# Performance work log

Measured on AMD Instinct MI355X. Metric: run time of the kernel, lower is better.

The kernel has to match this reference:

```python
"""Interleaved hybrid streaming-encoder trunk (4 layers).

Layer i uses token mixer (i mod 2): even layers a chunk-causal gMLP spatial
gating unit, odd layers chunked band attention with a learned clipped
relative-position bias. Each layer is pre-RMSNorm + residual, followed by a
pre-RMSNorm SwiGLU FFN + residual. A final RMSNorm closes the trunk.

Inputs:  x (BATCH, SEQ, D_MODEL) float32 plus per-layer parameters.
Output:  (BATCH, SEQ, D_MODEL) float32.
"""
import jax, jax.numpy as jnp
from jax import lax

D_MODEL = 1024
BATCH = 2
SEQ = 8192
DEPTH = 4

CHUNK = 64
N_MIXERS = 2
EPS = 1e-6

SGU_BLOCK = 128
GMLP_HIDDEN = 2 * D_MODEL
SGU_GROUPS = 8
SGU_GROUP_DIM = GMLP_HIDDEN // SGU_GROUPS

N_HEADS = 16
HEAD_DIM = D_MODEL // N_HEADS
LEFT_CHUNKS = 8
BAND = (LEFT_CHUNKS + 1) * CHUNK
REL_MIN = -(CHUNK - 1)
REL_MAX = 128
N_REL = REL_MAX - REL_MIN + 1

D_FF = -(-(8 * D_MODEL) // (3 * 256)) * 256

N_A = (DEPTH + 1) // 2
N_B = DEPTH // 2


def rms_norm(x, g):
    xf = x.astype(jnp.float32)
    y = xf * lax.rsqrt(jnp.mean(xf * xf, axis=-1, keepdims=True) + EPS)
    return (y * g.astype(jnp.float32)).astype(x.dtype)


def gmlp_mixer(h, w_in, v_gain, w_s, b_s, w_out):
    """u * (W_s v + b) with W_s per channel group, block-causal at CHUNK granularity."""
    bsz, seq, _ = h.shape
    uv = jax.nn.gelu(h @ w_in)
    u, v = jnp.split(uv, 2, axis=-1)
    v = rms_norm(v, v_gain)
    nb = seq // SGU_BLOCK
    v = v.reshape(bsz, nb, SGU_BLOCK, SGU_GROUPS, SGU_GROUP_DIM)
    pos = jnp.arange(SGU_BLOCK)
    mask = (pos[None, :] // CHUNK) <= (pos[:, None] // CHUNK)
    w = w_s * mask.astype(w_s.dtype)[None]
    v = jnp.einsum('gpq,bnqgc->bnpgc', w, v) + b_s.T[None, None, :, :, None]
    y = u * v.reshape(bsz, seq, GMLP_HIDDEN)
    return y @ w_out


def chunk_attention(h, w_qkv, rel_bias, w_out):
    """Each CHUNK of queries attends to its own chunk and LEFT_CHUNKS previous chunks."""
    bsz, seq, _ = h.shape
    nc = seq // CHUNK
    qkv = (h @ w_qkv).reshape(bsz, seq, 3, N_HEADS, HEAD_DIM)
    q, k, v = qkv[:, :, 0], qkv[:, :, 1], qkv[:, :, 2]
    pad = LEFT_CHUNKS * CHUNK
    kp = jnp.pad(k, ((0, 0), (pad, 0), (0, 0), (0, 0)))
    vp = jnp.pad(v, ((0, 0), (pad, 0), (0, 0), (0, 0)))
    qi = jnp.arange(CHUNK)[:, None]
    kj = jnp.arange(BAND)[None, :]
    rel_idx = jnp.clip(qi - (kj - pad), REL_MIN, REL_MAX) - REL_MIN
    bias = rel_bias[:, rel_idx].astype(jnp.float32)
    scale = HEAD_DIM ** -0.5

    def one_chunk(c):
        start = c * CHUNK
        qc = lax.dynamic_slice_in_dim(q, start, CHUNK, axis=1)
        kc = lax.dynamic_slice_in_dim(kp, start, BAND, axis=1)
        vc = lax.dynamic_slice_in_dim(vp, start, BAND, axis=1)
        s = jnp.einsum('bqhd,bkhd->bhqk', qc, kc).astype(jnp.float32) * scale + bias
        valid = kj >= pad - start
        s = jnp.where(valid[None, None], s, -jnp.inf)
        p = jax.nn.softmax(s, axis=-1).astype(vc.dtype)
        return jnp.einsum('bhqk,bkhd->bqhd', p, vc)

    o = lax.map(one_chunk, jnp.arange(nc))
    o = jnp.moveaxis(o, 0, 1).reshape(bsz, seq, N_HEADS * HEAD_DIM)
    return o @ w_out


def swiglu(h, w_gate, w_up, w_down):
    return (jax.nn.silu(h @ w_gate) * (h @ w_up)) @ w_down


def setup_inputs(seed: int = 0) -> dict:
    key = jax.random.key(seed)
    ks = jax.random.split(key, 16)
    f32 = jnp.float32

    def nrm(k, shape, scale):
        return jax.random.normal(k, shape, f32) * scale

    return {
        "x": jax.random.normal(ks[0], (BATCH, SEQ, D_MODEL), f32),
        "norm_mix_g": 1.0 + nrm(ks[1], (DEPTH, D_MODEL), 0.05),
        "norm_ffn_g": 1.0 + nrm(ks[2], (DEPTH, D_MODEL), 0.05),
        "final_g": 1.0 + nrm(ks[3], (D_MODEL,), 0.05),
        "a_w_in": nrm(ks[4], (N_A, D_MODEL, 2 * GMLP_HIDDEN), D_MODEL ** -0.5),
        "a_v_gain": 1.0 + nrm(ks[5], (N_A, GMLP_HIDDEN), 0.05),
        "a_w_s": nrm(ks[6], (N_A, SGU_GROUPS, SGU_BLOCK, SGU_BLOCK), 0.5 * SGU_BLOCK ** -0.5),
        "a_b_s": 1.0 + nrm(ks[7], (N_A, SGU_GROUPS, SGU_BLOCK), 0.1),
        "a_w_out": nrm(ks[8], (N_A, GMLP_HIDDEN, D_MODEL), GMLP_HIDDEN ** -0.5),
        "b_w_qkv": nrm(ks[9], (N_B, D_MODEL, 3 * N_HEADS * HEAD_DIM), D_MODEL ** -0.5),
        "b_rel_bias": nrm(ks[10], (N_B, N_HEADS, N_REL), 0.5),
        "b_w_out": nrm(ks[11], (N_B, N_HEADS * HEAD_DIM, D_MODEL), (N_HEADS * HEAD_DIM) ** -0.5),
        "ffn_w_gate": nrm(ks[12], (DEPTH, D_MODEL, D_FF), D_MODEL ** -0.5),
        "ffn_w_up": nrm(ks[13], (DEPTH, D_MODEL, D_FF), D_MODEL ** -0.5),
        "ffn_w_down": nrm(ks[14], (DEPTH, D_FF, D_MODEL), D_FF ** -0.5),
    }


def reference(x, norm_mix_g, norm_ffn_g, final_g, a_w_in, a_v_gain, a_w_s, a_b_s,
              a_w_out, b_w_qkv, b_rel_bias, b_w_out, ffn_w_gate, ffn_w_up, ffn_w_down):
    for i in range(DEPTH):
        j = i // N_MIXERS
        hn = rms_norm(x, norm_mix_g[i])
        if i % N_MIXERS == 0:
            x = x + gmlp_mixer(hn, a_w_in[j], a_v_gain[j], a_w_s[j], a_b_s[j], a_w_out[j])
        else:
            x = x + chunk_attention(hn, b_w_qkv[j], b_rel_bias[j], b_w_out[j])
        hn = rms_norm(x, norm_ffn_g[i])
        x = x + swiglu(hn, ffn_w_gate[i], ffn_w_up[i], ffn_w_down[i])
    return rms_norm(x, final_g)
```

## Files before the change

### kernel.hip

```cpp
#include <hip/hip_runtime.h>
#include <cstdio>
#include <cstdint>
#ifndef PROBE
#define PROBE 0
#endif
namespace pg8 {
#define PG8_LAS __attribute__((address_space(3)))
typedef unsigned short bf16_t;
typedef short bf16x8 __attribute__((ext_vector_type(8)));
typedef float f32x4 __attribute__((ext_vector_type(4)));
typedef unsigned u32x4 __attribute__((ext_vector_type(4)));
constexpr int BM = 256, BK = 64, HALF = 128, HTB = HALF * BK * 2  , STAGE_BYTES = 8 * HTB, NXCD = 8, WGM = 8;

__host__ __device__ __forceinline__ int lds_byte(int r, int c) { const int st = (r >> 4) * 2 + (c >> 5), rr = r & 15, cc = c & 31, ob = rr * 64 + cc * 2; return st * 1024 + (ob ^ (((ob >> 9) & 1) << 5)); }
__host__ __device__ __forceinline__ void stage_rc(int b, int& R, int& C) { const int st = b / 1024, sb = b % 1024, swz = sb ^ (((sb >> 9) & 1) << 5); R = (st >> 1) * 16 + swz / 64; C = (st & 1) * 32 + (swz % 64) / 2; }
__host__ __device__ __forceinline__ int perm32(int rho) { const int n = rho >> 4, i = rho & 15; return 8 * (i >> 2) + 4 * n + (i & 3); }

struct Unit { int pm, pn; };
struct Gemm { const bf16_t* A; const bf16_t* Bt; int M, N, K, lda; };

struct StaticOrder {
    int nM, nN, nwg, G, c;
    __host__ __device__ void init(int M, int N, int G_, int c_) { nM = M / BM; nN = N / BM; nwg = nM * nN; G = G_; c = c_; }
    __host__ __device__ bool next(int i, Unit& u) const {
// ... 194 lines not shown
            const bool last = (t == ntl - 2);
            const int t1 = (t + 1 >= nt) ? t + 1 - nt : t + 1, t2 = (t + 2 >= nt) ? t + 2 - nt : t + 2;
            const char* a1 = cA + (size_t)t1 * kstep;
            const char* a2 = last ? nA : cA + (size_t)t2 * kstep; const char* b2 = last ? nB : cB + (size_t)t2 * kstep;
            const char* a3 = a2 + kstep; const char* b3 = b2 + kstep;
            if (last && has_next) S.a_ready(nxt);
            if constexpr (SP2) {
            PG8_LDB(B0, 0, 0); PG8_LDB(B1, 0, 1); PG8_SCHED; PG8_LDA(At, 0, 0); PG8_STAGE(PG8_SA(1, 1), a1 + hstepA, voffA);
            PG8_WAIT_V(8); PG8_WAIT_L(0); PG8_BAR; PG8_MMA(0, 0, At, B0); PG8_MMA(0, 1, At, B1); PG8_BAR; PG8_SCHED;
            PG8_LDA(At, 0, 1); PG8_STAGE(PG8_SB(0, 0), b2, voffB); PG8_STAGE(PG8_SB(0, 1), b2 + hstep, voffB); PG8_STAGE(PG8_SA(0, 0), a2, voffA);
            PG8_WAIT_V(8); PG8_WAIT_L(0); PG8_BAR; PG8_MMA(1, 0, At, B0); PG8_MMA(1, 1, At, B1); PG8_BAR; PG8_SCHED;
            PG8_LDB(B0, 1, 0); PG8_LDB(B1, 1, 1); PG8_SCHED; PG8_LDA(At, 1, 0); PG8_STAGE(PG8_SA(0, 1), a2 + hstepA, voffA);
            PG8_WAIT_V(8); PG8_WAIT_L(0); PG8_BAR; PG8_MMA(0, 0, At, B0); PG8_MMA(0, 1, At, B1); PG8_BAR; PG8_SCHED;
            PG8_LDA(At, 1, 1); PG8_STAGE(PG8_SB(1, 0), b3, voffB); PG8_STAGE(PG8_SB(1, 1), b3 + hstep, voffB); PG8_STAGE(PG8_SA(1, 0), a3, voffA);
            PG8_WAIT_V(8); PG8_WAIT_L(0); PG8_BAR; PG8_MMA(1, 0, At, B0); PG8_MMA(1, 1, At, B1); PG8_BAR; PG8_SCHED;
            } else {
            PG8_LDB(B0, 0, 0); PG8_SCHED; PG8_LDA(At, 0, 0); PG8_STAGE(PG8_SA(1, 1), a1 + hstepA, voffA);
            PG8_WAIT_L(8); PG8_BAR; PG8_WAIT_L(0); PG8_MMA(0, 0, At, B0); PG8_BAR; PG8_SCHED;
            PG8_LDB(B1, 0, 1); PG8_STAGE(PG8_SB(0, 0), b2, voffB);
            PG8_BAR; PG8_WAIT_L(0); PG8_MMA(0, 1, At, B1); PG8_BAR;
            PG8_LDA(At, 0, 1); PG8_STAGE(PG8_SA(0, 0), a2, voffA);
            PG8_BAR; PG8_WAIT_L(0); PG8_MMA(1, 0, At, B0); PG8_BAR; PG8_SCHED;
            PG8_STAGE(PG8_SB(0, 1), b2 + hstep, voffB);
            PG8_WAIT_V(6); PG8_BAR; PG8_MMA(1, 1, At, B1); PG8_BAR;
            PG8_LDB(B0, 1, 0); PG8_SCHED; PG8_LDA(At, 1, 0); PG8_STAGE(PG8_SA(0, 1), a2 + hstepA, voffA);
            PG8_WAIT_L(8); PG8_BAR; PG8_WAIT_L(0); PG8_MMA(0, 0, At, B0); PG8_BAR; PG8_SCHED;
            PG8_LDB(B1, 1, 1); PG8_STAGE(PG8_SB(1, 0), b3, voffB);
            PG8_BAR; PG8_WAIT_L(0); PG8_MMA(0, 1, At, B1); PG8_BAR;
            PG8_LDA(At, 1, 1); PG8_STAGE(PG8_SA(1, 0), a3, voffA);
            PG8_BAR; PG8_WAIT_L(0); PG8_MMA(1, 0, At, B0); PG8_BAR; PG8_SCHED;
            PG8_STAGE(PG8_SB(1, 1), b3 + hstep, voffB);
            PG8_WAIT_V(6); PG8_BAR; PG8_MMA(1, 1, At, B1); PG8_BAR;
            }
        }
        if constexpr (ALIGN_EPI) { if (wr == 0) PG8_BAR; }
        if constexpr (!Epi::AFTER_DRAIN) { E(acc, cur, wr, wc, fr, fq); if (PROBE == 8 && Epi::PROBE_TWICE) { asm volatile("" ::: "memory"); E(acc, cur, wr, wc, fr, fq); } S.done(cur); }
        if (!has_next) break;
#pragma unroll
        for (int a = 0; a < 2; ++a)
#pragma unroll
            for (int b = 0; b < 2; ++b)
#pragma unroll
                for (int m = 0; m < 4; ++m)
#pragma unroll
                    for (int n = 0; n < 2; ++n) acc[a][b][m][n] = (f32x4){0.f, 0.f, 0.f, 0.f};
        cur = nxt; cA = nA; cB = nB; ++ui;
        if constexpr (ALIGN_EPI) { if (wr == 1) PG8_BAR; }
    }
    PG8_WAIT_V(0);
    if constexpr (!ALIGN_EPI) { if (wr == 0) PG8_BAR; }
    PG8_BAR;
    if constexpr (Epi::AFTER_DRAIN) { E.fused(acc, cur, wr, wc, fr, fq, lds, wid, lane); S.done(cur); }
#undef PG8_SA
#undef PG8_SB
#undef PG8_STAGE
#undef PG8_LDA
#undef PG8_LDB
#undef PG8_MMA
#undef PG8_WAIT_V
#undef PG8_WAIT_L
#undef PG8_BAR
#undef PG8_SCHED
}
}

constexpr int NWAVES = 8;
constexpr int BATCH = 2, SEQ = 8192, D = 1024, DEPTH = 4, M = BATCH * SEQ;
constexpr int GH = 2048, GH2 = 4096, SGU_G = 8, SGU_P = 128, SGU_C = 256;
constexpr int NH = 16, HD = 64, NREL = 192, CHUNK = 64;
constexpr int FF = 2816, FF2 = 5632;
constexpr float EPS = 1e-6f;
constexpr float LOG2E = 1.4426950408889634f;
constexpr float QSCALE = 0.125f * LOG2E;

#ifndef MK_PER_PHASE
#define MK_PER_PHASE 0
#endif
constexpr int N_PHASES = 22;

constexpr size_t MiB = 1u << 20;
constexpr size_t WS_CTL = 0, CTL_ZERO_BYTES = 64 * 1024;
constexpr size_t WS_XSS = 1 * MiB;
constexpr size_t WS_VSS = 2 * MiB;
constexpr size_t WS_W = 4 * MiB;
constexpr size_t WS_XB = 110 * MiB;
constexpr size_t WS_ACT = 142 * MiB;
constexpr size_t WS_END = 270 * MiB;
constexpr size_t WO_IN = 0, WO_AOUT = 8388608, WO_QKV = 12582912, WO_BOUT = 18874368, WO_GU = 20971520, WO_DN = 44040192, WO_END = 55574528;
static_assert(WS_W + WO_END * 2 <= WS_XB && WS_XB + (size_t)M * D * 2 <= WS_ACT && WS_ACT + (size_t)M * GH2 * 2 <= WS_END, "d_ws map");
constexpr int CW_BAR = 1024;

constexpr int RING_OFF = 0, RING_BYTES = 131072;
constexpr int LDSCTL_OFF = RING_BYTES, MISC_OFF = LDSCTL_OFF + 320;
constexpr int LDS_BYTES = 147456;
static_assert(MISC_OFF + 128 <= LDS_BYTES, "LDS map");

#define GAS __attribute__((address_space(1)))
#define LAS __attribute__((address_space(3)))
typedef unsigned short bf16;
typedef unsigned v4u __attribute__((ext_vector_type(4)));
typedef unsigned v2u __attribute__((ext_vector_type(2)));
typedef float f32x4 __attribute__((ext_vector_type(4)));
typedef float f32x16 __attribute__((ext_vector_type(16)));
typedef short bf16x8 __attribute__((ext_vector_type(8)));
typedef short s16x4 __attribute__((ext_vector_type(4)));
typedef GAS unsigned gu32;
#define RLX_AGENT __ATOMIC_RELAXED, __HIP_MEMORY_SCOPE_AGENT
#define LDS_WAIT() asm volatile("s_waitcnt lgkmcnt(0)" ::: "memory")
#define VM_WAIT() asm volatile("s_waitcnt vmcnt(0)" ::: "memory")
__device__ __forceinline__ unsigned pk2(float lo, float hi) { return pg8::cvt_pk_bf16(lo, hi); }
__device__ __forceinline__ float bf_lo(unsigned w) { return __uint_as_float(w << 16); }
__device__ __forceinline__ float bf_hi(unsigned w) { return __uint_as_float(w & 0xffff0000u); }
__device__ __forceinline__ float wave_sum(float v) {
#pragma unroll
    for (int o = 1; o < 64; o <<= 1) v += __shfl_xor(v, o);
    return v;
}
#define XB_TMO      128
#define XB_XCNT(j)  (256  + 64 * (j))
#define XB_XSUB(j)  (1280 + 64 * (j))
#define XB_XGEN(j)  (2304 + 64 * (j))
#define XB_TOP      3328
#define XB_TOPGEN   3392
#define XCD_BAR_WORDS 3456
#define XB_SPIN_CAP (1u << 18)

__device__ __forceinline__ unsigned xb_ld(unsigned* p)              { return __hip_atomic_load(p, __ATOMIC_RELAXED, __HIP_MEMORY_SCOPE_AGENT); }
__device__ __forceinline__ unsigned xb_add(unsigned* p, unsigned v) { return __hip_atomic_fetch_add(p, v, __ATOMIC_RELAXED, __HIP_MEMORY_SCOPE_AGENT); }
__device__ __forceinline__ unsigned xb_xcc_id() { return (unsigned)__builtin_amdgcn_s_getreg((3 << 11) | 20) & 0xFu; }
#define XB_SPIN(cond, bar) do { unsigned _sp = 0; while (cond) { __builtin_amdgcn_s_sleep(1); \
    if ((++_sp & 255u) == 0u) { if (xb_ld(&(bar)[XB_TMO])) break; if (_sp > XB_SPIN_CAP) { atomicAdd(&(bar)[XB_TMO], 1u); break; } } } } while (0)

struct XcdBarrier {
    unsigned* bar; unsigned x;
    volatile LAS unsigned* st;
};

__device__ __forceinline__ XcdBarrier xcd_barrier_post(unsigned* bar, volatile LAS unsigned* st) {
    XcdBarrier b; b.bar = bar; b.x = xb_xcc_id(); b.st = st;
    if (threadIdx.x == 0) (void)xb_add(&bar[XB_XCNT(b.x)], 1u);
    return b;
}
__device__ __forceinline__ void xcd_barrier_complete(unsigned* bar, unsigned x, unsigned& nloc, unsigned& nx) {
    const unsigned G = gridDim.x * gridDim.y * gridDim.z;
    unsigned sum, cnt, mine, sp = 0u;
    for (;;) {
        sum = 0u; cnt = 0u; mine = 0u;
#pragma unroll
        for (unsigned j = 0; j < 16; ++j) { const unsigned c = xb_ld(&bar[XB_XCNT(j)]); sum += c; cnt += (c > 0u) ? 1u : 0u; mine = (j == x) ? c : mine; }
        if (sum == G) break;
        __builtin_amdgcn_s_sleep(1);
        if ((++sp & 255u) == 0u) { if (xb_ld(&bar[XB_TMO])) break; if (sp > XB_SPIN_CAP) { atomicAdd(&bar[XB_TMO], 1u); break; } }
    }
    nloc = mine > 0u ? mine : 1u; nx = cnt > 0u ? cnt : 1u;
}

__device__ __forceinline__ void xcd_barrier(const XcdBarrier& b) {
    asm volatile("s_waitcnt vmcnt(0)" ::: "memory");
    __syncthreads();
    if (threadIdx.x == 0) {
        unsigned* bar = b.bar;
        __builtin_amdgcn_s_waitcnt(0);
        unsigned nloc = b.st[0], nx = b.st[1];
        if (nloc == 0u) { xcd_barrier_complete(bar, b.x, nloc, nx); b.st[0] = nloc; b.st[1] = nx; }
        const unsigned old = xb_add(&bar[XB_XSUB(b.x)], 1u);
        const unsigned gen = old / nloc;
        if (old + 1u == (gen + 1u) * nloc) {
            __builtin_amdgcn_fence(__ATOMIC_RELEASE, "agent");
            asm volatile("s_waitcnt vmcnt(0)" ::: "memory");
            const unsigned og = xb_add(&bar[XB_TOP], 1u);
            const unsigned tg = og / nx;
            if (og + 1u == (tg + 1u) * nx) xb_add(&bar[XB_TOPGEN], 1u);
            else XB_SPIN(xb_ld(&bar[XB_TOPGEN]) == tg, bar);
            __builtin_amdgcn_fence(__ATOMIC_ACQUIRE, "agent");
            xb_add(&bar[XB_XGEN(b.x)], 1u);
            asm volatile("s_waitcnt vmcnt(0)" ::: "memory");
        } else {
            XB_SPIN(xb_ld(&bar[XB_XGEN(b.x)]) == gen, bar);
            __builtin_amdgcn_fence(__ATOMIC_ACQUIRE, "agent");
            asm volatile("s_waitcnt vmcnt(0)" ::: "memory");
        }
    }
    __syncthreads();
}

__device__ __forceinline__ void p0_transpose_item(const float* W, const float* gain, int K, int N, bf16* WT, int drow0, int k0, int n0, LAS unsigned* scr, int lane) {
    const int kp = lane >> 4, n4 = lane & 15;
    f32x4 w[8][2];
    const float* src = W + (size_t)(k0 + 2 * kp) * N + n0 + 4 * n4;
#pragma unroll
    for (int i = 0; i < 8; ++i) { w[i][0] = *(const f32x4*)(src + (size_t)(8 * i) * N); w[i][1] = *(const f32x4*)(src + (size_t)(8 * i + 1) * N); }
    if (gain) {
#pragma unroll
        for (int i = 0; i < 8; ++i) { const float g0 = gain[k0 + 8 * i + 2 * kp], g1 = gain[k0 + 8 * i + 2 * kp + 1]; w[i][0] = w[i][0] * g0; w[i][1] = w[i][1] * g1; }
    }
#pragma unroll
    for (int i = 0; i < 8; ++i)
#pragma unroll
        for (int e = 0; e < 4; ++e) scr[(4 * n4 + e) * 33 + 4 * i + kp] = pk2(w[i][0][e], w[i][1][e]);
    LDS_WAIT(); asm volatile("" ::: "memory");
    const int c = lane & 7;
#pragma unroll
    for (int jn = 0; jn < 8; ++jn) { const int n = (lane >> 3) + 8 * jn; const LAS unsigned* s = scr + n * 33 + 4 * c;
        v4u o; o.x = s[0]; o.y = s[1]; o.z = s[2]; o.w = s[3];
        pg8::store16(WT + (size_t)(drow0 + n) * K + k0 + 8 * c, o); }
    LDS_WAIT(); asm volatile("" ::: "memory");
}
struct Ptrs {
    const float *x, *norm_mix_g, *norm_ffn_g, *final_g, *a_w_in, *a_v_gain, *a_w_s, *a_b_s, *a_w_out, *b_w_qkv, *b_rel_bias, *b_w_out, *ffn_w_gate, *ffn_w_up, *ffn_w_down;
    float* out; bf16* wt; bf16* xb; bf16* act; float* xss; float* vss;
};
__device__ __forceinline__ void p0_prologue(const Ptrs& P, LAS unsigned char* lds, int vcu, int G, int wave, int lane) {
    LAS unsigned* scr = (LAS unsigned*)(lds + RING_OFF + wave * 16384);
    const int gw = vcu * NWAVES + wave, NGW = G * NWAVES;
    constexpr int I_IN = 16 * 64, I_AOUT = 32 * 16, I_QKV = 16 * 48, I_BOUT = 16 * 16, I_GU = 16 * 44, I_DN = 44 * 16;
    constexpr int NITEMS = 2 * I_IN + 2 * I_AOUT + 2 * I_QKV + 2 * I_BOUT + 8 * I_GU + 4 * I_DN;
    for (int it = gw; it < NITEMS; it += NGW) {
        int r = it; const float* W; const float* gain = nullptr; bf16* dst; int K, N, mode = 0;
        if (r < 2 * I_IN) { const int j = r / I_IN; r -= j * I_IN; W = P.a_w_in + (size_t)j * D * GH2; gain = P.norm_mix_g + (2 * j) * D; K = D; N = GH2; dst = P.wt + WO_IN + (size_t)j * D * GH2; }
        else if ((r -= 2 * I_IN) < 2 * I_AOUT) { const int j = r / I_AOUT; r -= j * I_AOUT; W = P.a_w_out + (size_t)j * GH * D; K = GH; N = D; dst = P.wt + WO_AOUT + (size_t)j * GH * D; }
        else if ((r -= 2 * I_AOUT) < 2 * I_QKV) { const int j = r / I_QKV; r -= j * I_QKV; W = P.b_w_qkv + (size_t)j * D * 3 * D; gain = P.norm_mix_g + (2 * j + 1) * D; K = D; N = 3 * D; dst = P.wt + WO_QKV + (size_t)j * D * 3 * D; }
        else if ((r -= 2 * I_QKV) < 2 * I_BOUT) { const int j = r / I_BOUT; r -= j * I_BOUT; W = P.b_w_out + (size_t)j * D * D; K = D; N = D; dst = P.wt + WO_BOUT + (size_t)j * D * D; }
        else if ((r -= 2 * I_BOUT) < 4 * I_GU) { const int i = r / I_GU; r -= i * I_GU; W = P.ffn_w_gate + (size_t)i * D * FF; gain = P.norm_ffn_g + i * D; K = D; N = FF; dst = P.wt + WO_GU + (size_t)i * D * FF2; mode = 1; }
        else if ((r -= 4 * I_GU) < 4 * I_GU) { const int i = r / I_GU; r -= i * I_GU; W = P.ffn_w_up + (size_t)i * D * FF; gain = P.norm_ffn_g + i * D; K = D; N = FF; dst = P.wt + WO_GU + (size_t)i * D * FF2; mode = 2; }
        else { r -= 4 * I_GU; const int i = r / I_DN; r -= i * I_DN; W = P.ffn_w_down + (size_t)i * FF * D; K = FF; N = D; dst = P.wt + WO_DN + (size_t)i * FF * D; }
        const int nblk = N / 64, kb = r / nblk, nb = r % nblk, k0 = 64 * kb, n0 = 64 * nb;
        const int drow0 = (mode == 0) ? n0 : ((n0 >> 7) * 256 + (n0 & 127) + (mode == 2 ? 128 : 0));
        p0_transpose_item(W, gain, K, N, dst, drow0, k0, n0, scr, lane);
    }
    for (int m = gw; m < M; m += 2 * NGW) {
        const int m2 = (m + NGW < M) ? m + NGW : m;
        const GAS f32x4* xr = (const GAS f32x4*)(P.x + (size_t)m * D) + lane; const GAS f32x4* xr2 = (const GAS f32x4*)(P.x + (size_t)m2 * D) + lane; f32x4 v[4], v2[4]; float s = 0.f, s2 = 0.f;
#pragma unroll
        for (int j = 0; j < 4; ++j) { v[j] = xr[64 * j]; v2[j] = xr2[64 * j]; }
#pragma unroll
        for (int j = 0; j < 4; ++j) { s += (v[j].x * v[j].x + v[j].y * v[j].y) + (v[j].z * v[j].z + v[j].w * v[j].w); s2 += (v2[j].x * v2[j].x + v2[j].y * v2[j].y) + (v2[j].z * v2[j].z + v2[j].w * v2[j].w); }
        s = wave_sum(s); s2 = wave_sum(s2);
        GAS unsigned long long* o8 = (GAS unsigned long long*)(P.xb + (size_t)m * D) + lane; GAS unsigned long long* o82 = (GAS unsigned long long*)(P.xb + (size_t)m2 * D) + lane;
#pragma unroll
        for (int j = 0; j < 4; ++j) { o8[64 * j] = (unsigned long long)pk2(v[j].x, v[j].y) | ((unsigned long long)pk2(v[j].z, v[j].w) << 32);
            o82[64 * j] = (unsigned long long)pk2(v2[j].x, v2[j].y) | ((unsigned long long)pk2(v2[j].z, v2[j].w) << 32); }
        if (lane < pg8::NSLOT_X) { P.xss[(size_t)m * pg8::NSLOT_X + lane] = (lane == 0) ? s : 0.f; P.xss[(size_t)m2 * pg8::NSLOT_X + lane] = (lane == 0) ? s2 : 0.f; }
    }
}

constexpr int SP_A_PITCH = 272, SP_V_PITCH = 528;
constexpr int SP_A_OFF = 0, SP_V_OFF = 36864, SP_R_OFF = 106496;
typedef short v4i16_t __attribute__((ext_vector_type(4)));
__device__ __forceinline__ s16x4 tr_read(const LAS unsigned char* p) { return __builtin_bit_cast(s16x4, __builtin_amdgcn_ds_read_tr16_b64_v4i16((LAS v4i16_t*)p)); }
template <bool DRY> __device__ __forceinline__ void spatial_phase(const Ptrs& P, int j, LAS unsigned char* lds, int vcu, int G, int tid, int wave, int lane) {
    asm volatile("" : "+v"(tid), "+v"(lane));
    bf16* uv = P.act;
    LAS unsigned char* Aimg = lds + SP_A_OFF; LAS unsigned char* Vimg = lds + SP_V_OFF; LAS float* rsL = (LAS float*)(lds + SP_R_OFF);
    const int fr = lane & 15, fq = lane >> 4;
    for (int unit = vcu; unit < (M / SGU_P) * SGU_G; unit += G) {
        const int nb = unit >> 3, g = unit & 7, row0 = nb * SGU_P;
        if (tid < SGU_P) { const f32x4* p = (const f32x4*)(P.vss + (size_t)(row0 + tid) * pg8::NSLOT_V); float s = 0.f;
#pragma unroll
            for (int k = 0; k < 8; ++k) { const f32x4 v = p[k]; s += (v[0] + v[1]) + (v[2] + v[3]); }
            rsL[tid] = __builtin_amdgcn_rsqf(s * (1.0f / GH) + EPS); }
        { v4u t[8];
#pragma unroll
            for (int i = 0; i < 8; ++i) { const int pc = tid + 512 * i, q = pc >> 5, ch = pc & 31; t[i] = *(const v4u*)(uv + (size_t)(row0 + q) * GH2 + GH + g * SGU_C + ch * 8); }
#pragma unroll
            for (int i = 0; i < 8; ++i) { const int pc = tid + 512 * i, q = pc >> 5, ch = pc & 31; *(LAS v4u*)(Vimg + q * SP_V_PITCH + ch * 16) = t[i]; } }
        __syncthreads();
        { const float* ws = P.a_w_s + ((size_t)j * SGU_G + g) * SGU_P * SGU_P;
#pragma unroll
            for (int i = 0; i < 4; ++i) { const int e = tid + 512 * i, p = e >> 4, q0 = (e & 15) * 8;
                const f32x4 w0 = *(const f32x4*)(ws + p * SGU_P + q0), w1 = *(const f32x4*)(ws + p * SGU_P + q0 + 4);
                const f32x4 r0 = *(const LAS f32x4*)(rsL + q0), r1 = *(const LAS f32x4*)(rsL + q0 + 4);
                v4u o; o.x = pk2(w0[0] * r0[0], w0[1] * r0[1]); o.y = pk2(w0[2] * r0[2], w0[3] * r0[3]); o.z = pk2(w1[0] * r1[0], w1[1] * r1[1]); o.w = pk2(w1[2] * r1[2], w1[3] * r1[3]);
                *(LAS v4u*)(Aimg + p * SP_A_PITCH + q0 * 2) = o; } }
        __syncthreads();
        bf16x8 vf[2][4];
        { const LAS unsigned char* vb = Vimg + (8 * fq + ((lane & 15) >> 2)) * SP_V_PITCH + (32 * wave + 8 * (lane & 3)) * 2;
#pragma unroll
            for (int ks = 0; ks < 4; ++ks)
#pragma unroll
                for (int n = 0; n < 2; ++n) { const s16x4 lo = tr_read(vb + ks * 32 * SP_V_PITCH + n * 8), hi = tr_read(vb + ks * 32 * SP_V_PITCH + 4 * SP_V_PITCH + n * 8);
                    vf[n][ks] = (bf16x8){lo[0], lo[1], lo[2], lo[3], hi[0], hi[1], hi[2], hi[3]}; } }
        const int cc = g * SGU_C + 32 * wave + 8 * fq;
        const f32x4 gn0 = *(const f32x4*)(P.a_v_gain + (size_t)j * GH + cc), gn1 = *(const f32x4*)(P.a_v_gain + (size_t)j * GH + cc + 4);
#pragma unroll
        for (int pt = 0; pt < 8; ++pt) {
            f32x4 a0 = {0.f, 0.f, 0.f, 0.f}, a1 = {0.f, 0.f, 0.f, 0.f};
            const LAS unsigned char* ab = Aimg + (16 * pt + fr) * SP_A_PITCH + (8 * fq) * 2;
#pragma unroll
            for (int ks = 0; ks < 4; ++ks) if (ks < (pt < 4 ? 2 : 4)) { const bf16x8 af = *(const LAS bf16x8*)(ab + ks * 64);
                a0 = __builtin_amdgcn_mfma_f32_16x16x32_bf16(vf[0][ks], af, a0, 0, 0, 0); a1 = __builtin_amdgcn_mfma_f32_16x16x32_bf16(vf[1][ks], af, a1, 0, 0, 0); }
            const int p = 16 * pt + fr; bf16* up = uv + (size_t)(row0 + p) * GH2 + cc;
            const float b = P.a_b_s[((size_t)j * SGU_G + g) * SGU_P + p];
            const v4u u8 = *(const v4u*)up;
            v4u o;
            o.x = pk2(bf_lo(u8.x) * (gn0[0] * a0[0] + b), bf_hi(u8.x) * (gn0[1] * a0[1] + b)); o.y = pk2(bf_lo(u8.y) * (gn0[2] * a0[2] + b), bf_hi(u8.y) * (gn0[3] * a0[3] + b));
            o.z = pk2(bf_lo(u8.z) * (gn1[0] * a1[0] + b), bf_hi(u8.z) * (gn1[1] * a1[1] + b)); o.w = pk2(bf_lo(u8.w) * (gn1[2] * a1[2] + b), bf_hi(u8.w) * (gn1[3] * a1[3] + b));
            if (DRY) *(v4u*)(P.xb + (size_t)(row0 + p) * D + (g & 3) * SGU_C + 32 * wave + 8 * fq) = o; else pg8::store16(up, o);
        }
        __syncthreads();
    }
}

constexpr int AT_K = 0, AT_V = 16384, AT_BT = 32768, AT_WS = 33792, AT_OST = 36864;
__device__ __forceinline__ int crow(int r, int hi) { return (r & 3) + 8 * (r >> 2) + 4 * hi; }
template <bool DRY> __device__ __forceinline__ void attn_phase(const Ptrs& P, int j, LAS unsigned char* lds, int vcu, int G, int tid, int wave, int lane) {
    asm volatile("" : "+v"(tid), "+v"(lane));
    bf16* Q = P.act; const bf16* Kt = P.act + (size_t)M * D; const bf16* Vt = P.act + (size_t)2 * M * D;
    const int r32 = lane & 31, hi = lane >> 5, ci = wave >> 1, qh = wave & 1;
    LAS float* bt = (LAS float*)(lds + AT_BT); LAS float* wsf = (LAS float*)(lds + AT_WS) + wave * 64;
    const int srow = tid >> 3, sch = tid & 7;
    for (int unit = vcu; unit < BATCH * NH * (SEQ / 256); unit += G) {
        const int bh = unit >> 5, cq = unit & 31, b = bh >> 4, h = bh & 15;
        const size_t rowbase = (size_t)b * SEQ;
        if (tid < NREL) bt[tid] = P.b_rel_bias[((size_t)j * NH + h) * NREL + tid] * LOG2E;
        const size_t qrow = rowbase + (size_t)(4 * cq + ci) * CHUNK + 32 * qh;
        bf16x8 qr[4];
#pragma unroll
        for (int d0 = 0; d0 < 4; ++d0) qr[d0] = *(const bf16x8*)(Q + (qrow + r32) * D + h * HD + d0 * 16 + hi * 8);
        float mrun = -1e30f, lrun = 0.f; f32x16 o0 = {}, o1 = {};
        const int s_lo = (4 * cq >= 8) ? 0 : 8 - 4 * cq;
        v4u kreg, vreg;
        { const size_t kr = (rowbase + (size_t)(4 * cq - 8 + s_lo) * CHUNK + srow) * D + h * HD + sch * 8; kreg = *(const v4u*)(Kt + kr); vreg = *(const v4u*)(Vt + kr); }
        { const int sl = (s_lo & 1) * 8192; *(LAS v4u*)(lds + AT_K + sl + sch * 1024 + srow * 16) = kreg; *(LAS v4u*)(lds + AT_V + sl + (sch >> 2) * 4096 + srow * 64 + (sch & 3) * 16) = vreg; }
        for (int s = s_lo; s < 12; ++s) {
            __syncthreads();
            if (s + 1 < 12) { const size_t kr = (rowbase + (size_t)(4 * cq - 8 + s + 1) * CHUNK + srow) * D + h * HD + sch * 8; kreg = *(const v4u*)(Kt + kr); vreg = *(const v4u*)(Vt + kr); }
            const int delta = ci + 8 - s;
            if (delta >= 0 && delta <= 8) {
                const LAS unsigned char* Ks = lds + AT_K + (s & 1) * 8192; const LAS unsigned char* Vs = lds + AT_V + (s & 1) * 8192;
                f32x16 p0, p1;
                { const float c0 = (delta >= 3) ? bt[NREL - 1] : 0.f;
#pragma unroll
                    for (int r = 0; r < 16; ++r) { p0[r] = c0; p1[r] = c0; } }
                { const LAS unsigned char* kb = Ks + hi * 1024 + r32 * 16;
#pragma unroll
                    for (int d0 = 0; d0 < 4; ++d0) { const bf16x8 k0 = *(const LAS bf16x8*)(kb + d0 * 2048), k1 = *(const LAS bf16x8*)(kb + d0 * 2048 + 512);
                        p0 = __builtin_amdgcn_mfma_f32_32x32x16_bf16(k0, qr[d0], p0, 0, 0, 0); p1 = __builtin_amdgcn_mfma_f32_32x32x16_bf16(k1, qr[d0], p1, 0, 0, 0); } }
                if (delta < 3) {
                    const int base = 64 * delta + 32 * qh + r32 + 63;
#pragma unroll
                    for (int r = 0; r < 16; ++r) { const int k0 = crow(r, hi); int i0 = base - k0, i1 = base - k0 - 32; i0 = i0 > NREL - 1 ? NREL - 1 : i0; i1 = i1 > NREL - 1 ? NREL - 1 : i1; i0 = i0 < 0 ? 0 : i0; i1 = i1 < 0 ? 0 : i1;
                        p0[r] += bt[i0]; p1[r] += bt[i1]; }
                }
                float mx = p0[0];
#pragma unroll
                for (int r = 1; r < 16; ++r) mx = fmaxf(mx, p0[r]);
#pragma unroll
                for (int r = 0; r < 16; ++r) mx = fmaxf(mx, p1[r]);
                mx = fmaxf(mx, __shfl_xor(mx, 32));
                const float mnew = fmaxf(mrun, mx), alpha = __builtin_amdgcn_exp2f(mrun - mnew);
                float psum = 0.f;
#pragma unroll
                for (int r = 0; r < 16; ++r) { p0[r] = __builtin_amdgcn_exp2f(p0[r] - mnew); p1[r] = __builtin_amdgcn_exp2f(p1[r] - mnew); psum += p0[r] + p1[r]; }
                lrun = lrun * alpha + psum; mrun = mnew;
                if (hi == 0) wsf[r32] = alpha;
#pragma unroll
                for (int r = 0; r < 16; ++r) { const float f = wsf[crow(r, hi)]; o0[r] *= f; o1[r] *= f; }
                v4u pw[4];
                pw[0] = (v4u){pk2(p0[0], p0[1]), pk2(p0[2], p0[3]), pk2(p0[4], p0[5]), pk2(p0[6], p0[7])};
                pw[1] = (v4u){pk2(p0[8], p0[9]), pk2(p0[10], p0[11]), pk2(p0[12], p0[13]), pk2(p0[14], p0[15])};
                pw[2] = (v4u){pk2(p1[0], p1[1]), pk2(p1[2], p1[3]), pk2(p1[4], p1[5]), pk2(p1[6], p1[7])};
                pw[3] = (v4u){pk2(p1[8], p1[9]), pk2(p1[10], p1[11]), pk2(p1[12], p1[13]), pk2(p1[14], p1[15])};
                const LAS unsigned char* vb = Vs + ((lane >> 4) & 1) * 32 + (lane & 3) * 8 + (4 * hi + ((lane & 15) >> 2)) * 64;
#pragma unroll
                for (int ks = 0; ks < 4; ++ks) { const bf16x8 pa = __builtin_bit_cast(bf16x8, pw[ks]);
                    { const s16x4 lo = tr_read(vb + ks * 1024), hh = tr_read(vb + ks * 1024 + 512); const bf16x8 vfr = (bf16x8){lo[0], lo[1], lo[2], lo[3], hh[0], hh[1], hh[2], hh[3]};
                        o0 = __builtin_amdgcn_mfma_f32_32x32x16_bf16(pa, vfr, o0, 0, 0, 0); }
                    { const s16x4 lo = tr_read(vb + 4096 + ks * 1024), hh = tr_read(vb + 4096 + ks * 1024 + 512); const bf16x8 vfr = (bf16x8){lo[0], lo[1], lo[2], lo[3], hh[0], hh[1], hh[2], hh[3]};
                        o1 = __builtin_amdgcn_mfma_f32_32x32x16_bf16(pa, vfr, o1, 0, 0, 0); } }
            }
            if (s + 1 < 12) { const int sl = ((s + 1) & 1) * 8192; *(LAS v4u*)(lds + AT_K + sl + sch * 1024 + srow * 16) = kreg; *(LAS v4u*)(lds + AT_V + sl + (sch >> 2) * 4096 + srow * 64 + (sch & 3) * 16) = vreg; }
        }
        lrun += __shfl_xor(lrun, 32);
        if (hi == 0) wsf[32 + r32] = lrun;
        { LAS bf16* stg = (LAS bf16*)(lds + AT_OST) + wave * 2048;
#pragma unroll
            for (int r = 0; r < 16; ++r) { const int orow = crow(r, hi); const float rl = __builtin_amdgcn_rcpf(wsf[32 + orow]);
                stg[orow * 64 + r32] = (bf16)(pk2(o0[r] * rl, 0.f) & 0xffffu); stg[orow * 64 + 32 + r32] = (bf16)(pk2(o1[r] * rl, 0.f) & 0xffffu); }
            bf16* Ow = (DRY ? P.xb : Q) + qrow * D + h * HD;
#pragma unroll
            for (int i = 0; i < 4; ++i) { const int row = i * 8 + (lane >> 3), ch = lane & 7; const v4u v = *(const LAS v4u*)(stg + row * 64 + ch * 8); pg8::store16(Ow + (size_t)row * D + ch * 8, v); } }
        __syncthreads();
    }
}

__device__ __forceinline__ void final_phase(const Ptrs& P, int vcu, int G, int wave, int lane) {
    const int gw = vcu * NWAVES + wave, NGW = G * NWAVES;
    f32x4 gn[4];
#pragma unroll
    for (int j = 0; j < 4; ++j) gn[j] = ((const f32x4*)P.final_g)[lane + 64 * j];
    for (int m = gw; m < M; m += NGW) {
        const f32x4 sv = *(const f32x4*)(P.xss + (size_t)m * pg8::NSLOT_X + (lane & 3) * 4);
        float s = (sv[0] + sv[1]) + (sv[2] + sv[3]); s += __shfl_xor(s, 1); s += __shfl_xor(s, 2);
        const float r = __builtin_amdgcn_rsqf(s * (1.0f / D) + EPS);
        GAS f32x4* xr = (GAS f32x4*)(P.out + (size_t)m * D) + lane;
#pragma unroll
        for (int j = 0; j < 4; ++j) { const f32x4 v = xr[64 * j]; xr[64 * j] = v * r * gn[j]; }
    }
}

struct Args { const float* in[15]; float* out; unsigned char* ws; int ph_lo, ph_hi; };
static_assert(sizeof(Args) == 17 * 8 + 8, "Args has no padding");
__global__ void __launch_bounds__(NWAVES * 64, 2) trunk_fwd(Args args) {
    extern __shared__ __attribute__((aligned(16))) unsigned char lds_raw[];
    LAS unsigned char* lds = (LAS unsigned char*)lds_raw;
    volatile LAS unsigned* MISC = (volatile LAS unsigned*)(lds + MISC_OFF);
    const int tid = threadIdx.x, lane = tid & 63, wave = __builtin_amdgcn_readfirstlane(tid >> 6);
    const int G = gridDim.x; const int bx = blockIdx.x; const int vcu = (G % 8 == 0) ? (bx % 8) * (G / 8) + bx / 8 : bx;
    unsigned char* ws = args.ws;
    gu32* ctl = (gu32*)(ws + WS_CTL);
    Ptrs P;
    P.x = args.in[0]; P.norm_mix_g = args.in[1]; P.norm_ffn_g = args.in[2]; P.final_g = args.in[3]; P.a_w_in = args.in[4]; P.a_v_gain = args.in[5]; P.a_w_s = args.in[6]; P.a_b_s = args.in[7];
    P.a_w_out = args.in[8]; P.b_w_qkv = args.in[9]; P.b_rel_bias = args.in[10]; P.b_w_out = args.in[11]; P.ffn_w_gate = args.in[12]; P.ffn_w_up = args.in[13]; P.ffn_w_down = args.in[14];
    P.out = args.out; P.wt = (bf16*)(ws + WS_W); P.xb = (bf16*)(ws + WS_XB); P.act = (bf16*)(ws + WS_ACT); P.xss = (float*)(ws + WS_XSS); P.vss = (float*)(ws + WS_VSS);
    for (int u = tid; u < (LDS_BYTES - LDSCTL_OFF) / 4; u += NWAVES * 64) ((LAS unsigned*)(lds + LDSCTL_OFF))[u] = 0u;
    __syncthreads();
    XcdBarrier bar; bar.bar = (unsigned*)(ctl + CW_BAR); bar.x = 0; bar.st = nullptr;
    if (!MK_PER_PHASE) bar = xcd_barrier_post((unsigned*)(ctl + CW_BAR), MISC + 8);
    const int lo = args.ph_lo, hi = args.ph_hi;
#ifndef DBG_MASK
#define DBG_MASK 0xff
#endif
#define IN(k) (lo <= (k) && (k) < hi)
#define SEAM(k) do { if (IN(k) && IN((k) + 1)) { xcd_barrier(bar); if (PROBE == 1) xcd_barrier(bar); } } while (0)

    if ((DBG_MASK & 1) && IN(0)) { p0_prologue(P, lds, vcu, G, wave, lane); if (PROBE == 2) { __syncthreads(); p0_prologue(P, lds, vcu, G, wave, lane); } }
    SEAM(0);
#pragma unroll 1
    for (int layer = 0; layer < DEPTH; ++layer) {
        const int j = layer >> 1, ph = 1 + 5 * layer;
        const bf16* wgu = P.wt + WO_GU + (size_t)layer * D * FF2; const bf16* wdn = P.wt + WO_DN + (size_t)layer * FF * D;
        if ((layer & 1) == 0) {
            if ((DBG_MASK & 2) && IN(ph)) { pg8::Gemm g{P.xb, P.wt + WO_IN + (size_t)j * D * GH2, M, GH2, D, D}; pg8::StaticOrder S; S.init(M, GH2, G, bx);
                pg8::EpiGeluStats E{P.act, GH2, P.xss, P.vss, GH / 256, EPS};
                pg8::gemm_phase<pg8::EpiGeluStats, pg8::StaticOrder, true, true>(lds + RING_OFF, g, S, E);
                if (PROBE == 5) { __syncthreads(); pg8::gemm_phase<pg8::EpiGeluStats, pg8::StaticOrder, true, true>(lds + RING_OFF, g, S, E); } }
            SEAM(ph);
            if ((DBG_MASK & 4) && IN(ph + 1)) { if (PROBE == 4) spatial_phase<true>(P, j, lds, vcu, G, tid, wave, lane); spatial_phase<false>(P, j, lds, vcu, G, tid, wave, lane); }
            SEAM(ph + 1);
            if ((DBG_MASK & 8) && IN(ph + 2)) { pg8::Gemm g{P.act, P.wt + WO_AOUT + (size_t)j * GH * D, M, D, GH, GH2}; pg8::StaticOrder S; S.init(M, D, G, bx);
                pg8::EpiResid E{layer == 0 ? P.x : P.out, P.out, P.xb, P.xss, D};
                pg8::gemm_phase<pg8::EpiResid, pg8::StaticOrder, false, true>(lds + RING_OFF, g, S, E); }
            SEAM(ph + 2);
        } else {
            if ((DBG_MASK & 16) && IN(ph)) { pg8::Gemm g{P.xb, P.wt + WO_QKV + (size_t)j * D * 3 * D, M, 3 * D, D, D}; pg8::StaticOrder S; S.init(M, 3 * D, G, bx);
                pg8::EpiQkv E{P.act, D, (size_t)M * D, P.xss, EPS, QSCALE};
                pg8::gemm_phase<pg8::EpiQkv, pg8::StaticOrder, true, true>(lds + RING_OFF, g, S, E);
                if (PROBE == 7) { __syncthreads(); pg8::gemm_phase<pg8::EpiQkv, pg8::StaticOrder, true, true>(lds + RING_OFF, g, S, E); } }
            SEAM(ph);
            if ((DBG_MASK & 32) && IN(ph + 1)) { if (PROBE == 3) attn_phase<true>(P, j, lds, vcu, G, tid, wave, lane); attn_phase<false>(P, j, lds, vcu, G, tid, wave, lane); }
            SEAM(ph + 1);
            if ((DBG_MASK & 8) && IN(ph + 2)) { pg8::Gemm g{P.act, P.wt + WO_BOUT + (size_t)j * D * D, M, D, D, D}; pg8::StaticOrder S; S.init(M, D, G, bx);
                pg8::EpiResid E{P.out, P.out, P.xb, P.xss, D};
                pg8::gemm_phase<pg8::EpiResid, pg8::StaticOrder, false, true>(lds + RING_OFF, g, S, E); }
            SEAM(ph + 2);
        }
        if ((DBG_MASK & 64) && IN(ph + 3)) { pg8::Gemm g{P.xb, wgu, M, FF2, D, D}; pg8::StaticOrder S; S.init(M, FF2, G, bx);
            pg8::EpiSwiglu E{P.act, FF, P.xss, EPS};
            pg8::gemm_phase<pg8::EpiSwiglu, pg8::StaticOrder, true, true>(lds + RING_OFF, g, S, E);
            if (PROBE == 6) { __syncthreads(); pg8::gemm_phase<pg8::EpiSwiglu, pg8::StaticOrder, true, true>(lds + RING_OFF, g, S, E); } }
        SEAM(ph + 3);
        if ((DBG_MASK & 8) && IN(ph + 4)) { pg8::Gemm g{P.act, wdn, M, D, FF, FF}; pg8::StaticOrder S; S.init(M, D, G, bx);
            pg8::EpiResid E{P.out, P.out, P.xb, P.xss, D};
            pg8::gemm_phase<pg8::EpiResid, pg8::StaticOrder, false, true>(lds + RING_OFF, g, S, E); }
        SEAM(ph + 4);
    }
    if ((DBG_MASK & 128) && IN(N_PHASES - 1)) final_phase(P, vcu, G, wave, lane);
#undef IN
#undef SEAM
}

extern "C" void kernel_launch(void* const* d_in, const int* in_sizes, int n_in, void* d_out, int out_size, void* d_ws, size_t ws_size, hipStream_t stream) {
    static int grid = 0;
    if (grid == 0) {
        if (n_in != 15 || in_sizes[0] != M * D || out_size != M * D || ws_size < WS_END) { fprintf(stderr, "kernel_launch: unexpected shapes (n_in %d, in0 %d, out %d, ws %zu < %zu); nothing launched\n", n_in, n_in > 0 ? in_sizes[0] : -1, out_size, ws_size, (size_t)WS_END); grid = -1; return; }
        int dev = 0, cus = 0, per_cu = 0;
        if (hipGetDevice(&dev) != hipSuccess || hipDeviceGetAttribute(&cus, hipDeviceAttributeMultiprocessorCount, dev) != hipSuccess) { grid = -1; return; }
        if (hipFuncSetAttribute((const void*)trunk_fwd, hipFuncAttributeMaxDynamicSharedMemorySize, LDS_BYTES) != hipSuccess) { fprintf(stderr, "kernel_launch: hipFuncSetAttribute failed\n"); grid = -1; return; }
        if (hipOccupancyMaxActiveBlocksPerMultiprocessor(&per_cu, (const void*)trunk_fwd, NWAVES * 64, LDS_BYTES) != hipSuccess || per_cu < 1) { fprintf(stderr, "kernel_launch: occupancy query reports %d workgroups per CU; nothing launched\n", per_cu); (void)hipGetLastError(); grid = -1; return; }
        grid = cus;
    }
    if (grid < 0) return;
    if (hipMemsetAsync((char*)d_ws + WS_CTL, 0, CTL_ZERO_BYTES, stream) != hipSuccess) return;
    Args a{};
    for (int i = 0; i < 15; ++i) a.in[i] = (const float*)d_in[i];
    a.out = (float*)d_out; a.ws = (unsigned char*)d_ws;
#if MK_PER_PHASE
    for (int p = 0; p < N_PHASES; ++p) { a.ph_lo = p; a.ph_hi = p + 1; hipLaunchKernelGGL(trunk_fwd, dim3(grid), dim3(NWAVES * 64), LDS_BYTES, stream, a); }
#else
    a.ph_lo = 0; a.ph_hi = N_PHASES;
    hipLaunchKernelGGL(trunk_fwd, dim3(grid), dim3(NWAVES * 64), LDS_BYTES, stream, a);
#endif
}
```

Before: 2.321 ms.

## Use async global-to-LDS loads and lazy softmax rescaling in band attention

K/V tiles now go straight from global memory into LDS through global_load_lds, replacing the register-staged load and store, with a vmcnt wait before each barrier. The online softmax uses a lazily updated running max: the max is fixed at the first visited chunk and the output and sum are rescaled only when some row's max exceeds it by a threshold. This removes the per-step exp and rescale work in most iterations. The row max uses 3-input max trees and permlane32_swap in place of shuffles, and the output store switches from store16 to a plain vector store. The threshold scheme gives up exact max subtraction, so if scores drift upward by less than the threshold each step, exponentials can grow large before a rescale fires.

```diff
diff --git a/kernel.hip b/kernel.hip
--- a/kernel.hip
+++ b/kernel.hip
@@ -520,34 +520,41 @@
 }
 
 constexpr int AT_K = 0, AT_V = 16384, AT_BT = 32768, AT_WS = 33792, AT_OST = 36864;
+constexpr float ATT_THR = 8.0f;
 __device__ __forceinline__ int crow(int r, int hi) { return (r & 3) + 8 * (r >> 2) + 4 * hi; }
+#define MX3(a, b, c) __builtin_fmaxf(__builtin_fmaxf((a), (b)), (c))
 template <bool DRY> __device__ __forceinline__ void attn_phase(const Ptrs& P, int j, LAS unsigned char* lds, int vcu, int G, int tid, int wave, int lane) {
     asm volatile("" : "+v"(tid), "+v"(lane));
     bf16* Q = P.act; const bf16* Kt = P.act + (size_t)M * D; const bf16* Vt = P.act + (size_t)2 * M * D;
     const int r32 = lane & 31, hi = lane >> 5, ci = wave >> 1, qh = wave & 1;
     LAS float* bt = (LAS float*)(lds + AT_BT); LAS float* wsf = (LAS float*)(lds + AT_WS) + wave * 64;
-    const int srow = tid >> 3, sch = tid & 7;
     for (int unit = vcu; unit < BATCH * NH * (SEQ / 256); unit += G) {
         const int bh = unit >> 5, cq = unit & 31, b = bh >> 4, h = bh & 15;
         const size_t rowbase = (size_t)b * SEQ;
         if (tid < NREL) bt[tid] = P.b_rel_bias[((size_t)j * NH + h) * NREL + tid] * LOG2E;
         const size_t qrow = rowbase + (size_t)(4 * cq + ci) * CHUNK + 32 * qh;
+        const int s_lo = (4 * cq >= 8) ? 0 : 8 - 4 * cq;
+        const long trow0 = (long)rowbase + (long)(4 * cq - 8) * CHUNK;
+        const bf16* ksrc = Kt + (trow0 + lane) * D + h * HD + wave * 8;
+        const bf16* vsrc = Vt + (trow0 + 16 * (wave & 3) + (lane >> 2)) * D + h * HD + (wave >> 2) * 32 + (lane & 3) * 8;
+#define ATT_DMA(t) do { const int sl_ = ((t) & 1) * 8192; \
+            __builtin_amdgcn_global_load_lds((const unsigned*)(ksrc + (long)(t) * CHUNK * D), (LAS unsigned*)(lds + AT_K + sl_ + wave * 1024), 16, 0, 0); \
+            __builtin_amdgcn_global_load_lds((const unsigned*)(vsrc + (long)(t) * CHUNK * D), (LAS unsigned*)(lds + AT_V + sl_ + wave * 1024), 16, 0, 0); } while (0)
+        ATT_DMA(s_lo);
         bf16x8 qr[4];
 #pragma unroll
         for (int d0 = 0; d0 < 4; ++d0) qr[d0] = *(const bf16x8*)(Q + (qrow + r32) * D + h * HD + d0 * 16 + hi * 8);
-        float mrun = -1e30f, lrun = 0.f; f32x16 o0 = {}, o1 = {};
-        const int s_lo = (4 * cq >= 8) ? 0 : 8 - 4 * cq;
-        v4u kreg, vreg;
-        { const size_t kr = (rowbase + (size_t)(4 * cq - 8 + s_lo) * CHUNK + srow) * D + h * HD + sch * 8; kreg = *(const v4u*)(Kt + kr); vreg = *(const v4u*)(Vt + kr); }
-        { const int sl = (s_lo & 1) * 8192; *(LAS v4u*)(lds + AT_K + sl + sch * 1024 + srow * 16) = kreg; *(LAS v4u*)(lds + AT_V + sl + (sch >> 2) * 4096 + srow * 64 + (sch & 3) * 16) = vreg; }
+        float mhat = 0.f, lrun = 0.f; f32x16 o0 = {}, o1 = {};
+        const int s_first = (ci > s_lo) ? ci : s_lo;
         for (int s = s_lo; s < 12; ++s) {
+            asm volatile("s_waitcnt vmcnt(0)" ::: "memory");
             __syncthreads();
-            if (s + 1 < 12) { const size_t kr = (rowbase + (size_t)(4 * cq - 8 + s + 1) * CHUNK + srow) * D + h * HD + sch * 8; kreg = *(const v4u*)(Kt + kr); vreg = *(const v4u*)(Vt + kr); }
+            if (s + 1 < 12) ATT_DMA(s + 1);
             const int delta = ci + 8 - s;
             if (delta >= 0 && delta <= 8) {
                 const LAS unsigned char* Ks = lds + AT_K + (s & 1) * 8192; const LAS unsigned char* Vs = lds + AT_V + (s & 1) * 8192;
                 f32x16 p0, p1;
-                { const float c0 = (delta >= 3) ? bt[NREL - 1] : 0.f;
+                { const float c0 = ((delta >= 3) ? bt[NREL - 1] : 0.f) - mhat;
 #pragma unroll
                     for (int r = 0; r < 16; ++r) { p0[r] = c0; p1[r] = c0; } }
                 { const LAS unsigned char* kb = Ks + hi * 1024 + r32 * 16;
@@ -560,20 +567,29 @@
                     for (int r = 0; r < 16; ++r) { const int k0 = crow(r, hi); int i0 = base - k0, i1 = base - k0 - 32; i0 = i0 > NREL - 1 ? NREL - 1 : i0; i1 = i1 > NREL - 1 ? NREL - 1 : i1; i0 = i0 < 0 ? 0 : i0; i1 = i1 < 0 ? 0 : i1;
                         p0[r] += bt[i0]; p1[r] += bt[i1]; }
                 }
-                float mx = p0[0];
-#pragma unroll
-                for (int r = 1; r < 16; ++r) mx = fmaxf(mx, p0[r]);
-#pragma unroll
-                for (int r = 0; r < 16; ++r) mx = fmaxf(mx, p1[r]);
-                mx = fmaxf(mx, __shfl_xor(mx, 32));
-                const float mnew = fmaxf(mrun, mx), alpha = __builtin_amdgcn_exp2f(mrun - mnew);
+                float rm;
+                { float a = MX3(p0[0], p0[1], p1[0]), c = MX3(p0[2], p0[3], p1[1]); a = MX3(a, p1[2], p1[3]);
+#pragma unroll
+                    for (int r = 4; r < 16; r += 4) { a = MX3(a, p0[r], p0[r + 1]); c = MX3(c, p0[r + 2], p0[r + 3]); a = MX3(a, p1[r], p1[r + 1]); c = MX3(c, p1[r + 2], p1[r + 3]); }
+                    rm = __builtin_fmaxf(a, c);
+                    auto rr = __builtin_amdgcn_permlane32_swap(__float_as_uint(rm), __float_as_uint(rm), false, false); rm = __builtin_fmaxf(__uint_as_float(rr[0]), __uint_as_float(rr[1])); }
+                if (s == s_first) {
+                    mhat = rm;
+#pragma unroll
+                    for (int r = 0; r < 16; ++r) { p0[r] -= rm; p1[r] -= rm; }
+                } else if (__any(rm > ATT_THR)) {
+                    const float dl = __builtin_fmaxf(rm, 0.f); mhat += dl;
+#pragma unroll
+                    for (int r = 0; r < 16; ++r) { p0[r] -= dl; p1[r] -= dl; }
+                    const float f = __builtin_amdgcn_exp2f(-dl); lrun *= f;
+                    if (hi == 0) wsf[r32] = f;
+#pragma unroll
+                    for (int r = 0; r < 16; ++r) { const float fr_ = wsf[crow(r, hi)]; o0[r] *= fr_; o1[r] *= fr_; }
+                }
                 float psum = 0.f;
 #pragma unroll
-                for (int r = 0; r < 16; ++r) { p0[r] = __builtin_amdgcn_exp2f(p0[r] - mnew); p1[r] = __builtin_amdgcn_exp2f(p1[r] - mnew); psum += p0[r] + p1[r]; }
-                lrun = lrun * alpha + psum; mrun = mnew;
-                if (hi == 0) wsf[r32] = alpha;
-#pragma unroll
-                for (int r = 0; r < 16; ++r) { const float f = wsf[crow(r, hi)]; o0[r] *= f; o1[r] *= f; }
+                for (int r = 0; r < 16; ++r) { p0[r] = __builtin_amdgcn_exp2f(p0[r]); p1[r] = __builtin_amdgcn_exp2f(p1[r]); psum += p0[r] + p1[r]; }
+                lrun += psum;
                 v4u pw[4];
                 pw[0] = (v4u){pk2(p0[0], p0[1]), pk2(p0[2], p0[3]), pk2(p0[4], p0[5]), pk2(p0[6], p0[7])};
                 pw[1] = (v4u){pk2(p0[8], p0[9]), pk2(p0[10], p0[11]), pk2(p0[12], p0[13]), pk2(p0[14], p0[15])};
@@ -587,9 +603,9 @@
                     { const s16x4 lo = tr_read(vb + 4096 + ks * 1024), hh = tr_read(vb + 4096 + ks * 1024 + 512); const bf16x8 vfr = (bf16x8){lo[0], lo[1], lo[2], lo[3], hh[0], hh[1], hh[2], hh[3]};
                         o1 = __builtin_amdgcn_mfma_f32_32x32x16_bf16(pa, vfr, o1, 0, 0, 0); } }
             }
-            if (s + 1 < 12) { const int sl = ((s + 1) & 1) * 8192; *(LAS v4u*)(lds + AT_K + sl + sch * 1024 + srow * 16) = kreg; *(LAS v4u*)(lds + AT_V + sl + (sch >> 2) * 4096 + srow * 64 + (sch & 3) * 16) = vreg; }
         }
-        lrun += __shfl_xor(lrun, 32);
+#undef ATT_DMA
+        { auto rr = __builtin_amdgcn_permlane32_swap(__float_as_uint(lrun), __float_as_uint(lrun), false, false); lrun = __uint_as_float(rr[0]) + __uint_as_float(rr[1]); }
         if (hi == 0) wsf[32 + r32] = lrun;
         { LAS bf16* stg = (LAS bf16*)(lds + AT_OST) + wave * 2048;
 #pragma unroll
@@ -597,10 +613,11 @@
                 stg[orow * 64 + r32] = (bf16)(pk2(o0[r] * rl, 0.f) & 0xffffu); stg[orow * 64 + 32 + r32] = (bf16)(pk2(o1[r] * rl, 0.f) & 0xffffu); }
             bf16* Ow = (DRY ? P.xb : Q) + qrow * D + h * HD;
 #pragma unroll
-            for (int i = 0; i < 4; ++i) { const int row = i * 8 + (lane >> 3), ch = lane & 7; const v4u v = *(const LAS v4u*)(stg + row * 64 + ch * 8); pg8::store16(Ow + (size_t)row * D + ch * 8, v); } }
+            for (int i = 0; i < 4; ++i) { const int row = i * 8 + (lane >> 3), ch = lane & 7; const v4u v = *(const LAS v4u*)(stg + row * 64 + ch * 8); *(v4u*)(Ow + (size_t)row * D + ch * 8) = v; } }
         __syncthreads();
     }
 }
+#undef MX3
 
 __device__ __forceinline__ void final_phase(const Ptrs& P, int vcu, int G, int wave, int lane) {
     const int gw = vcu * NWAVES + wave, NGW = G * NWAVES;
```

After: 2.304 ms. About the same (-0.8%).
